# Performance work log

Measured on AMD Instinct MI355X. Metric: run time of the kernel, lower is better.

Reference implementation:

```python
"""Hybrid bidirectional encoder layer with parallel head groups (Hymba-style).

Each layer: sandwich-RMSNorm around (a) a token-mixing sub-layer whose single combined
input projection feeds two parallel head groups, differential attention with symmetric
ALiBi (4 heads) and bidirectional chunked gated linear attention (GLA, 4 heads), whose
normalised head outputs are concatenated into one output projection; (b) a gated MLP
with a centred depthwise width-3 convolution on the gate branch before GELU; then (c) a
per-layer input embedding projected to D_MODEL, RMS-normalised and gated by a sigmoid of
the residual stream.

Inputs : x_prompt (BATCH, SEQ, D_MODEL), x_sample (DEC_BATCH, DEC_SEQ, D_MODEL),
         p_prompt (DEPTH, BATCH, SEQ, 256), p_sample (DEPTH, DEC_BATCH, DEC_SEQ, 256),
         per-layer weights stacked on a leading DEPTH axis.
Outputs: (y_prompt (BATCH, SEQ, D_MODEL), y_sample (DEC_BATCH, DEC_SEQ, D_MODEL)).
"""
import math
import jax, jax.numpy as jnp
from jax import lax

D_MODEL = 1024
BATCH = 16
SEQ = 2048
DEPTH = 1
DEC_BATCH = 1
DEC_SEQ = 16384

PLE_DIM = 256
DA_HEADS = 4
DA_QK_DIM = 64
DA_V_DIM = 2 * DA_QK_DIM
DA_WIDTH = DA_HEADS * DA_V_DIM
GLA_HEADS = 4
GLA_DK = 64
GLA_DV = 128
GLA_WIDTH = GLA_HEADS * GLA_DV
GLA_GATE_RANK = 16
GLA_GATE_NORM = 16.0
GLA_CHUNK = 64
MIX_WIDTH = DA_WIDTH + GLA_WIDTH
D_FF = 4 * D_MODEL
CONV_WIDTH = 3
Q_BLOCK = 128
NORM_EPS = 1e-6

IN_SPLITS = (DA_HEADS * 2 * DA_QK_DIM,
             DA_HEADS * 2 * DA_QK_DIM,
             DA_WIDTH,
             GLA_HEADS * GLA_DK,
             GLA_HEADS * GLA_DK,
             GLA_WIDTH,
             GLA_WIDTH,
             GLA_GATE_RANK,
             GLA_GATE_RANK)
IN_WIDTH = sum(IN_SPLITS)


def _split_points():
    pts, acc = [], 0
    for w in IN_SPLITS[:-1]:
        acc += w
        pts.append(acc)
    return pts


def rmsnorm(x, g):
    xf = x.astype(jnp.float32)
    y = xf * lax.rsqrt(jnp.mean(xf * xf, axis=-1, keepdims=True) + NORM_EPS)
    return (y * g.astype(jnp.float32)).astype(x.dtype)


def alibi_slopes(n):
    return jnp.asarray([2.0 ** (-8.0 * (h + 1) / n) for h in range(n)], jnp.float32)


def diff_attention(q, k, v, lam):
    """q,k: (B,S,H,2,d); v: (B,S,H,2d); lam scalar. Bidirectional, symmetric ALiBi."""
    B, S = q.shape[0], q.shape[1]
    nblk = S // Q_BLOCK
    scale = DA_QK_DIM ** -0.5
    slopes = alibi_slopes(DA_HEADS)
    kpos = jnp.arange(S, dtype=jnp.float32)
    qb = q.reshape(B, nblk, Q_BLOCK, DA_HEADS, 2, DA_QK_DIM).transpose(1, 0, 2, 3, 4, 5)

    def block(args):
        qi, blk = args
        qpos = (blk * Q_BLOCK + jnp.arange(Q_BLOCK)).astype(jnp.float32)
        dist = jnp.abs(qpos[:, None] - kpos[None, :])
        bias = -slopes[:, None, None] * dist[None]
        s = jnp.einsum('bqhmd,bkhmd->bhmqk', qi, k).astype(jnp.float32) * scale
        a = jax.nn.softmax(s + bias[None, :, None], axis=-1)
        w = a[:, :, 0] - lam * a[:, :, 1]
        return jnp.einsum('bhqk,bkhe->bqhe', w.astype(v.dtype), v)

    out = lax.map(block, (qb, jnp.arange(nblk)))
    return out.transpose(1, 0, 2, 3, 4).reshape(B, S, DA_HEADS, DA_V_DIM)


def gla_direction(q, k, v, g, include_diag):
    """Chunked GLA along increasing positions.
    q,k,g: (B,S,H,dk) (g = log decay, <=0), v: (B,S,H,dv) -> (B,S,H,dv) float32.
    S_t = diag(alpha_t) S_{t-1} + k_t v_t^T ; o_t = q_t S_t (or q_t alpha_t S_{t-1} if exclusive)."""
    B, S, H, dk = q.shape
    dv = v.shape[-1]
    C = GLA_CHUNK
    N = S // C
    f32 = jnp.float32
    qc = q.astype(f32).reshape(B, N, C, H, dk)
    kc = k.astype(f32).reshape(B, N, C, H, dk)
    vc = v.astype(f32).reshape(B, N, C, H, dv)
    gc = g.astype(f32).reshape(B, N, C, H, dk)
    b = jnp.cumsum(gc, axis=2)
    b_last = b[:, :, -1]
    q_t = qc * jnp.exp(b)
    k_t = kc * jnp.exp(-b)
    k_end = kc * jnp.exp(b_last[:, :, None] - b)
    mask = jnp.tril(jnp.ones((C, C), dtype=bool), 0 if include_diag else -1)
    att = jnp.where(mask, jnp.einsum('bnchd,bnshd->bnhcs', q_t, k_t), 0.0)
    o_intra = jnp.einsum('bnhcs,bnshe->bnche', att, vc)
    kv = jnp.einsum('bnshd,bnshe->nbhde', k_end, vc)
    decay = jnp.exp(b_last).transpose(1, 0, 2, 3)

    def step(state, inp):
        kv_n, dec_n = inp
        return dec_n[..., None] * state + kv_n, state

    s0 = jnp.zeros((B, H, dk, dv), f32)
    _, s_prev = lax.scan(step, s0, (kv, decay))
    o_inter = jnp.einsum('bnchd,nbhde->bnche', q_t, s_prev)
    return (o_intra + o_inter).reshape(B, S, H, dv)


def dwconv3(u, w, b):
    """Centred depthwise conv over positions, zero padded. u: (B,S,C), w: (3,C), b: (C,)."""
    up = jnp.pad(u, ((0, 0), (1, 1), (0, 0)))
    return up[:, :-2] * w[0] + up[:, 1:-1] * w[1] + up[:, 2:] * w[2] + b


def encoder_layer(x, p, lam_init, pre_mix_g, w_in, da_lq1, da_lk1, da_lq2, da_lk2,
                  da_norm_g, gla_w_gate_f, gla_b_gate_f, gla_w_gate_b, gla_b_gate_b,
                  gla_norm_g, w_out, post_mix_g, pre_ffn_g, w_ffn_up, ffn_conv_w,
                  ffn_conv_b, w_ffn_down, post_ffn_g, w_ple_gate, b_ple_gate,
                  w_ple_proj, ple_norm_g):
    B, S, _ = x.shape
    h = rmsnorm(x, pre_mix_g)
    proj = h @ w_in
    (da_q, da_k, da_v, gq, gk, gv, gr, lr_f, lr_b) = jnp.split(proj, _split_points(), axis=-1)

    lam = (jnp.exp(jnp.sum(da_lq1.astype(jnp.float32) * da_lk1.astype(jnp.float32)))
           - jnp.exp(jnp.sum(da_lq2.astype(jnp.float32) * da_lk2.astype(jnp.float32)))
           + lam_init)
    da = diff_attention(da_q.reshape(B, S, DA_HEADS, 2, DA_QK_DIM),
                        da_k.reshape(B, S, DA_HEADS, 2, DA_QK_DIM),
                        da_v.reshape(B, S, DA_HEADS, DA_V_DIM), lam)
    da = rmsnorm(da, da_norm_g) * (1.0 - lam_init)

    q = (gq * GLA_DK ** -0.5).reshape(B, S, GLA_HEADS, GLA_DK)
    k = gk.reshape(B, S, GLA_HEADS, GLA_DK)
    v = gv.reshape(B, S, GLA_HEADS, GLA_DV)
    g_f = (jax.nn.log_sigmoid((lr_f @ gla_w_gate_f + gla_b_gate_f).astype(jnp.float32))
           / GLA_GATE_NORM).reshape(B, S, GLA_HEADS, GLA_DK)
    g_b = (jax.nn.log_sigmoid((lr_b @ gla_w_gate_b + gla_b_gate_b).astype(jnp.float32))
           / GLA_GATE_NORM).reshape(B, S, GLA_HEADS, GLA_DK)
    o_f = gla_direction(q, k, v, g_f, True)
    o_b = jnp.flip(gla_direction(jnp.flip(q, 1), jnp.flip(k, 1), jnp.flip(v, 1),
                                 jnp.flip(g_b, 1), False), 1)
    gla = rmsnorm((o_f + o_b).astype(x.dtype), gla_norm_g)
    gla = gla * jax.nn.silu(gr.reshape(B, S, GLA_HEADS, GLA_DV))

    mix = jnp.concatenate([da.reshape(B, S, DA_WIDTH).astype(x.dtype),
                           gla.reshape(B, S, GLA_WIDTH).astype(x.dtype)], axis=-1) @ w_out
    x = x + rmsnorm(mix, post_mix_g)

    h = rmsnorm(x, pre_ffn_g)
    gate, up = jnp.split(h @ w_ffn_up, 2, axis=-1)
    act = jax.nn.gelu(dwconv3(gate, ffn_conv_w, ffn_conv_b)) * up
    x = x + rmsnorm(act @ w_ffn_down, post_ffn_g)

    e = rmsnorm(p.astype(x.dtype) @ w_ple_proj, ple_norm_g)
    x = x + jax.nn.sigmoid(x @ w_ple_gate + b_ple_gate) * e
    return x


def setup_inputs(seed: int = 0) -> dict:
    key = jax.random.key(seed)
    ks = iter(jax.random.split(key, 40))
    f32 = jnp.float32

    def nrm(shape, scale):
        return jax.random.normal(next(ks), shape, f32) * scale

    def gain(n):
        return 1.0 + nrm((DEPTH, n), 0.02)

    L = DEPTH
    return {
        'x_prompt': nrm((BATCH, SEQ, D_MODEL), 1.0),
        'x_sample': nrm((DEC_BATCH, DEC_SEQ, D_MODEL), 1.0),
        'p_prompt': nrm((DEPTH, BATCH, SEQ, PLE_DIM), 1.0),
        'p_sample': nrm((DEPTH, DEC_BATCH, DEC_SEQ, PLE_DIM), 1.0),
        'pre_mix_g': gain(D_MODEL),
        'w_in': nrm((L, D_MODEL, IN_WIDTH), D_MODEL ** -0.5),
        'da_lq1': nrm((L, DA_QK_DIM), 0.1),
        'da_lk1': nrm((L, DA_QK_DIM), 0.1),
        'da_lq2': nrm((L, DA_QK_DIM), 0.1),
        'da_lk2': nrm((L, DA_QK_DIM), 0.1),
        'da_norm_g': gain(DA_V_DIM),
        'gla_w_gate_f': nrm((L, GLA_GATE_RANK, GLA_HEADS * GLA_DK), GLA_GATE_RANK ** -0.5),
        'gla_b_gate_f': nrm((L, GLA_HEADS * GLA_DK), 0.1),
        'gla_w_gate_b': nrm((L, GLA_GATE_RANK, GLA_HEADS * GLA_DK), GLA_GATE_RANK ** -0.5),
        'gla_b_gate_b': nrm((L, GLA_HEADS * GLA_DK), 0.1),
        'gla_norm_g': gain(GLA_DV),
        'w_out': nrm((L, MIX_WIDTH, D_MODEL), MIX_WIDTH ** -0.5),
        'post_mix_g': gain(D_MODEL),
        'pre_ffn_g': gain(D_MODEL),
        'w_ffn_up': nrm((L, D_MODEL, 2 * D_FF), D_MODEL ** -0.5),
        'ffn_conv_w': nrm((L, CONV_WIDTH, D_FF), CONV_WIDTH ** -0.5),
        'ffn_conv_b': nrm((L, D_FF), 0.01),
        'w_ffn_down': nrm((L, D_FF, D_MODEL), D_FF ** -0.5),
        'post_ffn_g': gain(D_MODEL),
        'w_ple_gate': nrm((L, D_MODEL, D_MODEL), D_MODEL ** -0.5),
        'b_ple_gate': nrm((L, D_MODEL), 0.01),
        'w_ple_proj': nrm((L, PLE_DIM, D_MODEL), PLE_DIM ** -0.5),
        'ple_norm_g': gain(D_MODEL),
    }


def reference(x_prompt, x_sample, p_prompt, p_sample, pre_mix_g, w_in, da_lq1, da_lk1,
              da_lq2, da_lk2, da_norm_g, gla_w_gate_f, gla_b_gate_f, gla_w_gate_b,
              gla_b_gate_b, gla_norm_g, w_out, post_mix_g, pre_ffn_g, w_ffn_up,
              ffn_conv_w, ffn_conv_b, w_ffn_down, post_ffn_g, w_ple_gate, b_ple_gate,
              w_ple_proj, ple_norm_g):
    def trunk(x, p):
        for l in range(DEPTH):
            lam_init = 0.8 - 0.6 * math.exp(-0.3 * l)
            x = encoder_layer(x, p[l], lam_init, pre_mix_g[l], w_in[l], da_lq1[l],
                              da_lk1[l], da_lq2[l], da_lk2[l], da_norm_g[l],
                              gla_w_gate_f[l], gla_b_gate_f[l], gla_w_gate_b[l],
                              gla_b_gate_b[l], gla_norm_g[l], w_out[l], post_mix_g[l],
                              pre_ffn_g[l], w_ffn_up[l], ffn_conv_w[l], ffn_conv_b[l],
                              w_ffn_down[l], post_ffn_g[l], w_ple_gate[l], b_ple_gate[l],
                              w_ple_proj[l], ple_norm_g[l])
        return x

    y_prompt = trunk(x_prompt, p_prompt)
    y_sample = trunk(x_sample, p_sample)
    return (y_prompt, y_sample)
```

## Files before the change

### kernel.hip

```cpp
#include <hip/hip_runtime.h>
#include <hip/hip_cooperative_groups.h>
#include <cstdio>
#include <cstdint>
namespace cg = cooperative_groups;
namespace pg8 {
#define PG8_LAS __attribute__((address_space(3)))
typedef unsigned short bf16_t;
typedef short bf16x8 __attribute__((ext_vector_type(8)));
typedef float f32x4 __attribute__((ext_vector_type(4)));
typedef unsigned u32x4 __attribute__((ext_vector_type(4)));
constexpr int BM = 256, BK = 64, HALF = 128, HTB = HALF * BK * 2  , STAGE_BYTES = 8 * HTB, NXCD = 8, WGM = 8;

__host__ __device__ __forceinline__ int lds_byte(int r, int c) { const int st = (r >> 4) * 2 + (c >> 5), rr = r & 15, cc = c & 31, ob = rr * 64 + cc * 2; return st * 1024 + (ob ^ (((ob >> 9) & 1) << 5)); }
__host__ __device__ __forceinline__ void stage_rc(int b, int& R, int& C) { const int st = b / 1024, sb = b % 1024, swz = sb ^ (((sb >> 9) & 1) << 5); R = (st >> 1) * 16 + swz / 64; C = (st & 1) * 32 + (swz % 64) / 2; }
__host__ __device__ __forceinline__ int perm32(int rho) { const int n = rho >> 4, i = rho & 15; return 8 * (i >> 2) + 4 * n + (i & 3); }

struct Unit { int pm, pn; };
struct Gemm { const bf16_t* A; const bf16_t* Bt; int M, N, K; };

struct StaticOrder {
    int nM, nN, nwg, G, c;
    __host__ __device__ void init(int M, int N, int G_, int c_) { nM = M / BM; nN = N / BM; nwg = nM * nN; G = G_; c = c_; }
    __host__ __device__ bool next(int i, Unit& u) const {
        const long L = (long)i * G + c; if (L >= nwg) return false;
// ... 199 lines not shown
constexpr int LDP = 3328;
constexpr int C_DAQ = 0, C_DAK = 512, C_DAV = 1024, C_GQ = 1536, C_GK = 1792, C_GV = 2048, C_GR = 2560, C_LRF = 3072, C_LRB = 3088;
constexpr int DFF = 4096, NFIXROWS = 1536, NMAINT = MROWS / 256, NGRP = MROWS / 128;
constexpr float EPS = 1e-6f;
constexpr int NCHUNK = MROWS / 64;
constexpr size_t MiB = 1u << 20;
constexpr size_t WS_CTL = 0, WS_WUP = 1 * MiB, WS_WDOWN = 17 * MiB, WS_H = 25 * MiB, WS_ACT = 127 * MiB, WS_END = 511 * MiB;
constexpr size_t WS_PROJ = WS_ACT, WS_WIN = 439 * MiB, WS_WOUT = 446 * MiB, WS_DEC = 448 * MiB, WS_MIX = WS_ACT;
constexpr size_t WS_X2B = WS_ACT, WS_PB = 223 * MiB, WS_WGATE = 247 * MiB, WS_WPROJ = 249 * MiB, WS_GOUT = 250 * MiB, WS_EOUT = 346 * MiB;
constexpr size_t WS_WGT = 65536;
constexpr int CW_QCTR = 0, CW_LAM = 64, CW_NORM = 128, CW_BAR = 1024;
constexpr int CTL_ZERO_BYTES = 32768;
constexpr int RING_BYTES = 131072, MISC_OFF = RING_BYTES, LDS_BYTES = 147456;
constexpr int NWAVES = 8;

#define LAS __attribute__((address_space(3)))
typedef unsigned short bf16;
typedef unsigned v4u __attribute__((ext_vector_type(4)));
typedef unsigned v2u __attribute__((ext_vector_type(2)));
typedef float f32x4 __attribute__((ext_vector_type(4)));
typedef short bf16x8 __attribute__((ext_vector_type(8)));
typedef short s16x4 __attribute__((ext_vector_type(4)));
typedef float f32x16 __attribute__((ext_vector_type(16)));

__device__ __forceinline__ unsigned f2bf(float f) { unsigned u = __builtin_bit_cast(unsigned, f); return (u + 0x7fffu + ((u >> 16) & 1u)) >> 16; }
__device__ __forceinline__ unsigned pk2(float lo, float hi) { return f2bf(lo) | (f2bf(hi) << 16); }
__device__ __forceinline__ float bf2f(unsigned short b) { return __builtin_bit_cast(float, (unsigned)b << 16); }
__device__ __forceinline__ float bflo(unsigned w) { return __builtin_bit_cast(float, w << 16); }
__device__ __forceinline__ float bfhi(unsigned w) { return __builtin_bit_cast(float, w & 0xffff0000u); }
#define DPPF(v, ctrl, rmask) __builtin_bit_cast(float, __builtin_amdgcn_update_dpp(0, __builtin_bit_cast(int, (float)(v)), ctrl, rmask, 0xf, false))
__device__ __forceinline__ float wave_sum(float v) {
    v += DPPF(v, 0xB1, 0xf); v += DPPF(v, 0x4E, 0xf); v += DPPF(v, 0x141, 0xf); v += DPPF(v, 0x140, 0xf);
    v += DPPF(v, 0x142, 0xa); v += DPPF(v, 0x143, 0xc);
    return __builtin_bit_cast(float, __builtin_amdgcn_readlane(__builtin_bit_cast(int, v), 63));
}
__device__ __forceinline__ int crow(int r, int hi) { return (r & 3) + 8 * (r >> 2) + 4 * hi; }

struct Args {
    const float* in[28]; float* out; unsigned char* ws;
};

__device__ __forceinline__ void transpose_item(const float* W, int K, int N, bf16* WT, int k0, int n0src, int n0dst, LAS float* scr, int lane) {
#pragma unroll 8
    for (int i = 0; i < 32; ++i) { const int kk = 2 * i + (lane >> 5); scr[kk * 33 + (lane & 31)] = __builtin_nontemporal_load(W + (size_t)(k0 + kk) * N + n0src + (lane & 31)); }
    asm volatile("s_waitcnt lgkmcnt(0)" ::: "memory");
    const int c = lane & 7;
#pragma unroll
    for (int j = 0; j < 4; ++j) { const int n = (lane >> 3) + 8 * j; const LAS float* s = scr + (8 * c) * 33 + n;
        v4u o; o.x = pk2(s[0 * 33], s[1 * 33]); o.y = pk2(s[2 * 33], s[3 * 33]); o.z = pk2(s[4 * 33], s[5 * 33]); o.w = pk2(s[6 * 33], s[7 * 33]);
        *(v4u*)(WT + (size_t)(n0dst + n) * K + k0 + 8 * c) = o; }
    asm volatile("s_waitcnt lgkmcnt(0)" ::: "memory");
}
__device__ __forceinline__ const float* xrow_ptr(const Args& a, int row) { return row < NPROMPT ? a.in[0] + (size_t)row * DM : a.in[1] + (size_t)(row - NPROMPT) * DM; }
__device__ __forceinline__ const float* prow_ptr(const Args& a, int row) { return row < NPROMPT ? a.in[2] + (size_t)row * 256 : a.in[3] + (size_t)(row - NPROMPT) * 256; }

namespace da {
constexpr int SHM_V = 16384, SHM_K = 16384;
constexpr float THRL = 0.0f;
#define KSWZ(row, colB) ((row) * 256 + ((colB) ^ (((row) & 7) << 4)))
#define SBAR() __builtin_amdgcn_sched_barrier(0)
__device__ __forceinline__ unsigned cvtpk(float lo, float hi) { unsigned r; asm volatile("v_cvt_pk_bf16_f32 %0, %1, %2" : "=v"(r) : "v"(lo), "v"(hi)); return r; }
#define PK4(P, BASE, OUT) do { unsigned a0 = cvtpk(P[BASE + 0], P[BASE + 1]), a1 = cvtpk(P[BASE + 2], P[BASE + 3]);   \
    unsigned b0 = cvtpk(P[BASE + 4], P[BASE + 5]), b1 = cvtpk(P[BASE + 6], P[BASE + 7]);                              \
    auto r0 = __builtin_amdgcn_permlane32_swap(a0, b0, false, false); auto r1 = __builtin_amdgcn_permlane32_swap(a1, b1, false, false); \
    v4u w = {r0[0], r1[0], r0[1], r1[1]}; OUT = *reinterpret_cast<bf16x8*>(&w); } while (0)
__device__ __forceinline__ void sc_init(f32x16& p0, f32x16& p1, float dq, float nsl2, float m_ref, int side) {
  if (side != 0) { const float sg = (float)side; const float base0 = fmaf(sg * nsl2, dq, -m_ref), base1 = base0 - sg * 32.f * nsl2;
#pragma unroll
    for (int r = 0; r < 16; ++r) { const float c = -sg * nsl2 * (float)((r & 3) + 8 * (r >> 2)); p0[r] = base0 + c; p1[r] = base1 + c; }
  } else {
#pragma unroll
    for (int r = 0; r < 16; ++r) { const float kv = (float)((r & 3) + 8 * (r >> 2)); const float d0 = dq - kv, d1 = d0 - 32.f;
      p0[r] = fmaf(nsl2, __builtin_fabsf(d0), -m_ref); p1[r] = fmaf(nsl2, __builtin_fabsf(d1), -m_ref); }
  }
}
#define KFRAG(d0, which) (*reinterpret_cast<const bf16x8*>(Ks + KSWZ((which) * 32 + r32, (cbase + (d0) * 16 + hi * 8) * 2)))
__device__ __forceinline__ void qk_only(f32x16& p0, f32x16& p1, const char* Ks, const bf16x8* qr, int r32, int hi, int cbase) {
#pragma unroll
  for (int d0 = 0; d0 < 4; ++d0) { const bf16x8 b0 = KFRAG(d0, 0), b1 = KFRAG(d0, 1);
    p0 = __builtin_amdgcn_mfma_f32_32x32x16_bf16(b0, qr[d0], p0, 0, 0, 0); p1 = __builtin_amdgcn_mfma_f32_32x32x16_bf16(b1, qr[d0], p1, 0, 0, 0); }
}
__device__ __forceinline__ void qk_fin(f32x16& n0, f32x16& n1, const char* Ks, const bf16x8* qr, int r32, int hi, int cbase,
                                       const f32x16& q0, const f32x16& q1, float& l_reg, bf16x8& pa0, bf16x8& pa1, bf16x8& pa2, bf16x8& pa3) {
  bf16x8 ka0 = KFRAG(0, 0), ka1 = KFRAG(0, 1), kb0 = KFRAG(1, 0), kb1 = KFRAG(1, 1); float ps = 0.f;
  n0 = __builtin_amdgcn_mfma_f32_32x32x16_bf16(ka0, qr[0], n0, 0, 0, 0); n1 = __builtin_amdgcn_mfma_f32_32x32x16_bf16(ka1, qr[0], n1, 0, 0, 0);
  ka0 = KFRAG(2, 0); ka1 = KFRAG(2, 1);
#pragma unroll
  for (int r = 0; r < 8; ++r) ps += q0[r];
  PK4(q0, 0, pa0); asm volatile("" : "+v"(pa0), "+v"(ps)); SBAR();
  n0 = __builtin_amdgcn_mfma_f32_32x32x16_bf16(kb0, qr[1], n0, 0, 0, 0); n1 = __builtin_amdgcn_mfma_f32_32x32x16_bf16(kb1, qr[1], n1, 0, 0, 0);
  kb0 = KFRAG(3, 0); kb1 = KFRAG(3, 1);
#pragma unroll
  for (int r = 8; r < 16; ++r) ps += q0[r];
  PK4(q0, 8, pa1); asm volatile("" : "+v"(pa1), "+v"(ps)); SBAR();
  n0 = __builtin_amdgcn_mfma_f32_32x32x16_bf16(ka0, qr[2], n0, 0, 0, 0); n1 = __builtin_amdgcn_mfma_f32_32x32x16_bf16(ka1, qr[2], n1, 0, 0, 0);
#pragma unroll
  for (int r = 0; r < 8; ++r) ps += q1[r];
  PK4(q1, 0, pa2); asm volatile("" : "+v"(pa2), "+v"(ps)); SBAR();
  n0 = __builtin_amdgcn_mfma_f32_32x32x16_bf16(kb0, qr[3], n0, 0, 0, 0); n1 = __builtin_amdgcn_mfma_f32_32x32x16_bf16(kb1, qr[3], n1, 0, 0, 0);
#pragma unroll
  for (int r = 8; r < 16; ++r) ps += q1[r];
  PK4(q1, 8, pa3);
  { auto rr = __builtin_amdgcn_permlane32_swap(__float_as_uint(ps), __float_as_uint(ps), false, false); ps = __uint_as_float(rr[0]) + __uint_as_float(rr[1]); }
  l_reg += ps; SBAR();
}
__device__ __forceinline__ void fin_only(const f32x16& q0, const f32x16& q1, float& l_reg, bf16x8& pa0, bf16x8& pa1, bf16x8& pa2, bf16x8& pa3) {
  float ps = 0.f;
#pragma unroll
  for (int r = 0; r < 16; ++r) ps += q0[r];
#pragma unroll
  for (int r = 0; r < 16; ++r) ps += q1[r];
  { auto rr = __builtin_amdgcn_permlane32_swap(__float_as_uint(ps), __float_as_uint(ps), false, false); ps = __uint_as_float(rr[0]) + __uint_as_float(rr[1]); }
  l_reg += ps; PK4(q0, 0, pa0); PK4(q0, 8, pa1); PK4(q1, 0, pa2); PK4(q1, 8, pa3);
}
__device__ __forceinline__ int v_st(int k, int c) { const int kk = (k & ~0xC) | ((k & 4) << 1) | ((k & 8) >> 1); return ((kk >> 3) * 4 + (c >> 5)) * 512 + ((kk & 7) * 32 + (c & 31)) * 2; }
__device__ __forceinline__ int v_rd_base(int lane) { return ((lane & 3) << 3) | (((lane >> 2) & 3) << 6) | (((lane >> 4) & 1) << 5) | (((lane >> 5) & 1) << 8); }
constexpr int v_rd_off(int d0, int ks, int half) { return d0 * 512 + ks * 4096 + half * 2048; }
template <int OFF> __device__ __forceinline__ s16x4 tr_read(int vb) {
  s16x4 r; asm volatile("ds_read_b64_tr_b16 %0, %1 offset:%2" : "=&v"(r) : "v"(vb), "i"(OFF) : "memory"); return r;
}
template <int D0> __device__ __forceinline__ void pv_one(f32x16& od, int vb, bf16x8 pa0, bf16x8 pa1, bf16x8 pa2, bf16x8 pa3) {
  const s16x4 l0 = tr_read<v_rd_off(D0, 0, 0)>(vb), h0 = tr_read<v_rd_off(D0, 0, 1)>(vb), l1 = tr_read<v_rd_off(D0, 1, 0)>(vb), h1 = tr_read<v_rd_off(D0, 1, 1)>(vb);
  const s16x4 l2 = tr_read<v_rd_off(D0, 2, 0)>(vb), h2 = tr_read<v_rd_off(D0, 2, 1)>(vb), l3 = tr_read<v_rd_off(D0, 3, 0)>(vb), h3 = tr_read<v_rd_off(D0, 3, 1)>(vb);
  asm volatile("s_waitcnt lgkmcnt(0)" ::: "memory"); SBAR();
#define PK(L, H) (bf16x8){L[0], L[1], L[2], L[3], H[0], H[1], H[2], H[3]}
  od = __builtin_amdgcn_mfma_f32_32x32x16_bf16(pa0, PK(l0, h0), od, 0, 0, 0);
  od = __builtin_amdgcn_mfma_f32_32x32x16_bf16(pa1, PK(l1, h1), od, 0, 0, 0);
  od = __builtin_amdgcn_mfma_f32_32x32x16_bf16(pa2, PK(l2, h2), od, 0, 0, 0);
  od = __builtin_amdgcn_mfma_f32_32x32x16_bf16(pa3, PK(l3, h3), od, 0, 0, 0);
#undef PK
}
__device__ __forceinline__ void pv_exp(f32x16* o, int vb, bf16x8 pa0, bf16x8 pa1, bf16x8 pa2, bf16x8 pa3, f32x16& n0, f32x16& n1) {
  pv_one<0>(o[0], vb, pa0, pa1, pa2, pa3);
#pragma unroll
  for (int r = 0; r < 8; ++r) n0[r] = __builtin_amdgcn_exp2f(n0[r]);
  asm volatile("" : "+v"(n0)); SBAR(); pv_one<1>(o[1], vb, pa0, pa1, pa2, pa3);
#pragma unroll
  for (int r = 8; r < 16; ++r) n0[r] = __builtin_amdgcn_exp2f(n0[r]);
  asm volatile("" : "+v"(n0)); SBAR(); pv_one<2>(o[2], vb, pa0, pa1, pa2, pa3);
#pragma unroll
  for (int r = 0; r < 8; ++r) n1[r] = __builtin_amdgcn_exp2f(n1[r]);
  asm volatile("" : "+v"(n1)); SBAR(); pv_one<3>(o[3], vb, pa0, pa1, pa2, pa3);
#pragma unroll
  for (int r = 8; r < 16; ++r) n1[r] = __builtin_amdgcn_exp2f(n1[r]);
  asm volatile("" : "+v"(n1)); SBAR();
}
__device__ __forceinline__ void pv_d0(f32x16* o, int vb, bf16x8 pa0, bf16x8 pa1, bf16x8 pa2, bf16x8 pa3) {
  pv_one<0>(o[0], vb, pa0, pa1, pa2, pa3); pv_one<1>(o[1], vb, pa0, pa1, pa2, pa3); pv_one<2>(o[2], vb, pa0, pa1, pa2, pa3); pv_one<3>(o[3], vb, pa0, pa1, pa2, pa3);
}
__device__ __forceinline__ void attn_unit(const bf16* __restrict__ P, bf16* __restrict__ MIXIN, const float* __restrict__ gn, int seq0, int h, int q0, int nt, float kmax0, float kmax1, float slope, float lam, char* lds) {
  int tid_ = threadIdx.x; asm volatile("" : "+v"(tid_)); const int tid = tid_, wid = tid >> 6, lane = tid & 63, r32 = lane & 31, hi = lane >> 5, mp = wid >> 2, wq = wid & 3;
  char* V_lds = lds; char* K_lds = lds + 3 * SHM_V;
  float* ws = (float*)(lds + 3 * SHM_V + 3 * SHM_K) + wid * 64; float* li_l = ws; float* al_l = ws + 32;
  float l_reg = 0; f32x16 o[4] = {}; bf16x8 qr[4];
  const int qpos = q0 + wq * 32 + r32;
  const bf16* Qw = P + (size_t)(seq0 + qpos) * LDP + C_DAQ + h * 128 + mp * 64 + hi * 8;
#pragma unroll
  for (int d0 = 0; d0 < 4; ++d0) qr[d0] = *reinterpret_cast<const bf16x8*>(Qw + d0 * 16);
  const bf16* Kh = P + (size_t)seq0 * LDP + C_DAK + h * 128;
  int t0, t1; float m_reg;
  { const bf16* Kw = Kh + (size_t)qpos * LDP + mp * 64 + hi * 8; float qn = 0.f, sd = 0.f;
#pragma unroll
    for (int d0 = 0; d0 < 4; ++d0) { const bf16x8 kf = *reinterpret_cast<const bf16x8*>(Kw + d0 * 16);
#pragma unroll
      for (int e = 0; e < 8; ++e) { const float qv = bf2f((unsigned short)qr[d0][e]), kv = bf2f((unsigned short)kf[e]); qn += qv * qv; sd += qv * kv; } }
    qn += __shfl_xor(qn, 32); sd += __shfl_xor(sd, 32);
    const float ub = sqrtf(qn) * (mp ? kmax1 : kmax0) * 1.0001f;
    m_reg = fminf(ub, sd + 60.f);
    float bnd = ub - sd;
    bnd = fmaxf(bnd, __shfl_xor(bnd, 1)); bnd = fmaxf(bnd, __shfl_xor(bnd, 2)); bnd = fmaxf(bnd, __shfl_xor(bnd, 4)); bnd = fmaxf(bnd, __shfl_xor(bnd, 8)); bnd = fmaxf(bnd, __shfl_xor(bnd, 16));
    float* wsb = (float*)(lds + 3 * SHM_V + 3 * SHM_K);
    if (lane == 0) wsb[wid] = bnd;
    __syncthreads();
    float B = wsb[0];
#pragma unroll
    for (int w = 1; w < 8; ++w) B = fmaxf(B, wsb[w]);
    const float Wf = fminf((B + 24.f * 1.4426950408889634f) / (slope * 1.4426950408889634f) + 1.f, 1.0e6f); const int Wi = (int)Wf;
    const int lo = q0 - Wi, hi_ = q0 + 127 + Wi;
    t0 = lo > 0 ? (lo >> 6) : 0; t1 = (hi_ >> 6) + 1; if (t1 > nt) t1 = nt;
    if ((t1 - t0) & 1) { if (t0 > 0) --t0; else ++t1; }
    __syncthreads(); }
  const bf16* Vh = P + (size_t)seq0 * LDP + C_DAV + h * 128;
  const int sr = tid >> 4, sc = (tid & 15) * 8, vst0 = v_st(sr, sc), vst1 = v_st(32 + sr, sc);
  const int vb0 = (int)(uintptr_t)V_lds + v_rd_base(lane);
  const float nsl2 = -slope * 1.4426950408889634f;
  const float dqb = (float)(qpos - 4 * hi);
  const int cbase = mp * 64;
  const int jlo_ = q0 >> 6, jhi_ = (q0 + 127) >> 6;
  bf16x8 vsA0, vsA1, ksA0, ksA1;
#define SLOADA(k0) do { vsA0 = *(const bf16x8*)(&Vh[(size_t)((k0) + sr) * LDP + sc]); vsA1 = *(const bf16x8*)(&Vh[(size_t)((k0) + 32 + sr) * LDP + sc]); \
    ksA0 = *(const bf16x8*)(&Kh[(size_t)((k0) + sr) * LDP + sc]); ksA1 = *(const bf16x8*)(&Kh[(size_t)((k0) + 32 + sr) * LDP + sc]); } while (0)
#define SLOADB(k0) do { vsB0 = *(const bf16x8*)(&Vh[(size_t)((k0) + sr) * LDP + sc]); vsB1 = *(const bf16x8*)(&Vh[(size_t)((k0) + 32 + sr) * LDP + sc]); \
    ksB0 = *(const bf16x8*)(&Kh[(size_t)((k0) + sr) * LDP + sc]); ksB1 = *(const bf16x8*)(&Kh[(size_t)((k0) + 32 + sr) * LDP + sc]); } while (0)
#define SWRITEA(b) do { *(bf16x8*)(V_lds + (b) * SHM_V + vst0) = vsA0; *(bf16x8*)(V_lds + (b) * SHM_V + vst1) = vsA1; const int kc = sc * 2; \
    *(bf16x8*)(K_lds + (b) * SHM_K + KSWZ(sr, kc)) = ksA0; *(bf16x8*)(K_lds + (b) * SHM_K + KSWZ(32 + sr, kc)) = ksA1; } while (0)
#define SWRITEB(b) do { *(bf16x8*)(V_lds + (b) * SHM_V + vst0) = vsB0; *(bf16x8*)(V_lds + (b) * SHM_V + vst1) = vsB1; const int kc = sc * 2; \
    *(bf16x8*)(K_lds + (b) * SHM_K + KSWZ(sr, kc)) = ksB0; *(bf16x8*)(K_lds + (b) * SHM_K + KSWZ(32 + sr, kc)) = ksB1; } while (0)
#define SWAIT() asm volatile("s_waitcnt vmcnt(4)" ::: "memory")
#define RESC(a) do { if (__any((a) < 1.f)) { if (hi == 0) al_l[r32] = (a); asm volatile("s_waitcnt lgkmcnt(0)" ::: "memory"); \
    _Pragma("unroll") for (int d = 0; d < 4; ++d) _Pragma("unroll") for (int r = 0; r < 16; ++r) o[d][r] *= al_l[crow(r, hi)]; } } while (0)
#define DQ(j) (dqb - 64.f * (float)(j))
#define SIDE(j) (((j) < jlo_) ? 1 : (((j) > jhi_) ? -1 : 0))
  f32x16 pA0, pA1, pB0, pB1; bf16x8 pa0, pa1, pa2, pa3;
  SLOADA(t0 * 64); asm volatile("s_waitcnt vmcnt(0)" ::: "memory"); SWRITEA(0); __syncthreads();
  SLOADA((t0 + 1) * 64);
  sc_init(pA0, pA1, DQ(t0), nsl2, m_reg, SIDE(t0)); qk_only(pA0, pA1, K_lds, qr, r32, hi, cbase);
#pragma unroll
  for (int r = 0; r < 16; ++r) { pA0[r] = __builtin_amdgcn_exp2f(pA0[r]); pA1[r] = __builtin_amdgcn_exp2f(pA1[r]); }
  asm volatile("s_waitcnt vmcnt(0)" ::: "memory"); SWRITEA(1); __syncthreads();
  int slp = 0, slc = 1, sln = 2;
  for (int j = t0 + 1; j + 1 < t1; j += 2) {
    SLOADA((j + 1) * 64); SBAR();
    sc_init(pB0, pB1, DQ(j), nsl2, m_reg, SIDE(j)); SBAR();
    qk_fin(pB0, pB1, K_lds + slc * SHM_K, qr, r32, hi, cbase, pA0, pA1, l_reg, pa0, pa1, pa2, pa3);
    pv_exp(o, vb0 + slp * SHM_V, pa0, pa1, pa2, pa3, pB0, pB1);
    asm volatile("s_waitcnt vmcnt(0)" ::: "memory"); SWRITEA(sln); __syncthreads();
    { const int t_ = slp; slp = slc; slc = sln; sln = t_; }
    if (j + 2 < t1) SLOADA((j + 2) * 64); SBAR();
    sc_init(pA0, pA1, DQ(j + 1), nsl2, m_reg, SIDE(j + 1)); SBAR();
    qk_fin(pA0, pA1, K_lds + slc * SHM_K, qr, r32, hi, cbase, pB0, pB1, l_reg, pa0, pa1, pa2, pa3);
    pv_exp(o, vb0 + slp * SHM_V, pa0, pa1, pa2, pa3, pA0, pA1);
    if (j + 2 < t1) { asm volatile("s_waitcnt vmcnt(0)" ::: "memory"); SWRITEA(sln); } __syncthreads();
    { const int t_ = slp; slp = slc; slc = sln; sln = t_; }
  }
  sc_init(pB0, pB1, DQ(t1 - 1), nsl2, m_reg, SIDE(t1 - 1)); SBAR();
  qk_fin(pB0, pB1, K_lds + slc * SHM_K, qr, r32, hi, cbase, pA0, pA1, l_reg, pa0, pa1, pa2, pa3);
  pv_exp(o, vb0 + slp * SHM_V, pa0, pa1, pa2, pa3, pB0, pB1);
  fin_only(pB0, pB1, l_reg, pa0, pa1, pa2, pa3); SBAR();
  pv_d0(o, vb0 + slc * SHM_V, pa0, pa1, pa2, pa3);
  int tide_ = threadIdx.x; asm volatile("" : "+v"(tide_)); const int lanee = tide_ & 63, r32e = lanee & 31, hie = lanee >> 5, wide = tide_ >> 6, wqe = wide & 3, mpe = wide >> 2;
  if (hie == 0) li_l[r32e] = l_reg; asm volatile("s_waitcnt lgkmcnt(0)" ::: "memory");
  float rli[16];
#pragma unroll
  for (int r = 0; r < 16; ++r) rli[r] = __builtin_amdgcn_rcpf(li_l[crow(r, hie)]);
  asm volatile("s_waitcnt vmcnt(0)" ::: "memory");
  __syncthreads();
  float* X = (float*)lds;
  if (mpe == 1) {
#pragma unroll
    for (int d0 = 0; d0 < 4; ++d0)
#pragma unroll
      for (int r = 0; r < 16; ++r) X[(wqe * 64 + d0 * 16 + r) * 64 + lanee] = o[d0][r] * rli[r] * lam;
  }
  __syncthreads();
  if (mpe == 0) {
    float g4[4];
#pragma unroll
    for (int d0 = 0; d0 < 4; ++d0) g4[d0] = gn[d0 * 32 + r32e] * 0.8f;
#pragma unroll
    for (int d0 = 0; d0 < 4; ++d0)
#pragma unroll
      for (int r = 0; r < 16; ++r) o[d0][r] = o[d0][r] * rli[r] - X[(wqe * 64 + d0 * 16 + r) * 64 + lanee];
    bf16* Ow = MIXIN + (size_t)(seq0 + q0 + wqe * 32) * DM + h * 128 + r32e;
#pragma unroll
    for (int r = 0; r < 16; ++r) {
      float ss = o[0][r] * o[0][r] + o[1][r] * o[1][r] + o[2][r] * o[2][r] + o[3][r] * o[3][r];
      ss += __shfl_xor(ss, 1); ss += __shfl_xor(ss, 2); ss += __shfl_xor(ss, 4); ss += __shfl_xor(ss, 8); ss += __shfl_xor(ss, 16);
      const float sc_ = 1.0f / sqrtf(ss * (1.0f / 128.0f) + EPS);
      const int orow = crow(r, hie);
#pragma unroll
      for (int d0 = 0; d0 < 4; ++d0) Ow[(size_t)orow * DM + d0 * 32] = (bf16)f2bf(o[d0][r] * sc_ * g4[d0]);
    }
  }
  __syncthreads();
#undef SLOADA
#undef SLOADB
#undef SWRITEA
#undef SWRITEB
#undef SWAIT
#undef RESC
#undef DQ
#undef SIDE
}
}

namespace gla {
#define LBAR() do { asm volatile("s_waitcnt lgkmcnt(0)" ::: "memory"); __builtin_amdgcn_s_barrier(); asm volatile("" ::: "memory"); } while (0)
constexpr int GS = 68;
constexpr int VS = 272;
constexpr int ST72 = 72;
constexpr int L_BD = 0, L_ATTF = 0, L_ATTB = 9216, L_V = 34816, L_SF = 52224, L_SB = 69632, L_QTF = 87040, L_QTB = 96256, L_KTF = 105472, L_KTB = 114688, L_RS = 123904;
typedef LAS const char* lcp;
typedef short v4i16_t __attribute__((ext_vector_type(4)));
__device__ __forceinline__ bf16x8 frag(lcp base, int row0, int k0, int lane) { return *(LAS const bf16x8*)(base + ((row0 + (lane & 31)) * ST72 + k0 + 8 * (lane >> 5)) * 2); }
__device__ __forceinline__ s16x4 tr4(lcp p) { return __builtin_bit_cast(s16x4, __builtin_amdgcn_ds_read_tr16_b64_v4i16((LAS v4i16_t*)p)); }
__device__ __forceinline__ bf16x8 trfrag(lcp base, int rs, int k0, int n0, int lane) {
  const int g = lane >> 4, r = (lane & 15) >> 2, c = lane & 3;
  lcp p = base + (k0 + 8 * (g >> 1) + r) * rs + (n0 + 16 * (g & 1) + 4 * c) * 2;
  const s16x4 lo = tr4(p), hi = tr4(p + 4 * rs);
  return (bf16x8){lo[0], lo[1], lo[2], lo[3], hi[0], hi[1], hi[2], hi[3]};
}
__device__ __forceinline__ float logsig(float z) { return fminf(z, 0.f) - __logf(1.0f + __expf(-__builtin_fabsf(z))); }
struct GPre { v4u kk, qq; v4u vv[4]; v4u sfv[4], sbv[4]; bf16x8 lr0, lr1, wb; float bias; unsigned short grv[16]; };
template <bool G3>
__device__ __forceinline__ void load_pre(GPre& R, const bf16* __restrict__ P, const Args& a, const bf16* __restrict__ WGT, const bf16* __restrict__ STATE, int n, int h) {
  int tid_ = threadIdx.x; asm volatile("" : "+v"(tid_)); const int tid = tid_, lane = tid & 63, wid = __builtin_amdgcn_readfirstlane(tid >> 6), r32 = lane & 31, hi = lane >> 5, row0 = n * 64, s = tid >> 3, dg = tid & 7;
  R.kk = *(const v4u*)(P + (size_t)(row0 + s) * LDP + C_GK + h * 64 + dg * 8);
  if (G3) { R.qq = *(const v4u*)(P + (size_t)(row0 + s) * LDP + C_GQ + h * 64 + dg * 8);
    const int ct_ = wid >> 2, et_ = wid & 3;
#pragma unroll
    for (int r = 0; r < 16; ++r) R.grv[r] = P[(size_t)(row0 + 32 * ct_ + crow(r, hi)) * LDP + C_GR + h * 128 + 32 * et_ + r32]; }
  if (wid < 4) { const int dir = wid >> 1, dt = wid & 1, c = h * 64 + 32 * dt + r32;
    R.wb = *(const bf16x8*)(WGT + ((size_t)dir * 256 + c) * 16 + 8 * hi); R.bias = (dir ? a.in[14] : a.in[12])[c];
    R.lr0 = *(const bf16x8*)(P + (size_t)(row0 + r32) * LDP + (dir ? C_LRB : C_LRF) + 8 * hi); R.lr1 = *(const bf16x8*)(P + (size_t)(row0 + 32 + r32) * LDP + (dir ? C_LRB : C_LRF) + 8 * hi);
  } else { const int t = tid - 256, s2 = t >> 2, part = t & 3;
    { const v4u* src = (const v4u*)(P + (size_t)(row0 + s2) * LDP + C_GV + h * 128 + part * 32); R.vv[0] = src[0]; R.vv[1] = src[1]; R.vv[2] = src[2]; R.vv[3] = src[3]; }
    if (G3) { const v4u* sf = (const v4u*)(STATE + ((size_t)(0 * NCHUNK + n) * 4 + h) * 8192 + s2 * 128 + part * 32); const v4u* sb = (const v4u*)(STATE + ((size_t)(1 * NCHUNK + n) * 4 + h) * 8192 + s2 * 128 + part * 32);
#pragma unroll
      for (int i = 0; i < 4; ++i) { R.sfv[i] = sf[i]; R.sbv[i] = sb[i]; } }
  }
}
template <bool WITH_S>
// ... 405 lines not shown
```

Baseline: 2.721 ms.

## Double-buffer attention K/V LDS and software-pipeline PV transpose reads

The P·V step in the attention unit now issues the transposed LDS reads for the next 32-column block before running the MFMAs on the current one, so LDS latency overlaps matrix math. The K/V shared-memory ring drops from three buffers to two fixed slots, with an extra block barrier before each refill. This cuts LDS footprint, which may allow higher occupancy, at the cost of more synchronisation and higher register pressure from the extra fragment registers.

```diff
diff --git a/kernel.hip b/kernel.hip
--- a/kernel.hip
+++ b/kernel.hip
@@ -353,28 +353,43 @@
   od = __builtin_amdgcn_mfma_f32_32x32x16_bf16(pa3, PK(l3, h3), od, 0, 0, 0);
 #undef PK
 }
+#define RD8(D0, L, H) do { L[0] = tr_read<v_rd_off(D0, 0, 0)>(vb); H[0] = tr_read<v_rd_off(D0, 0, 1)>(vb); L[1] = tr_read<v_rd_off(D0, 1, 0)>(vb); H[1] = tr_read<v_rd_off(D0, 1, 1)>(vb); \
+    L[2] = tr_read<v_rd_off(D0, 2, 0)>(vb); H[2] = tr_read<v_rd_off(D0, 2, 1)>(vb); L[3] = tr_read<v_rd_off(D0, 3, 0)>(vb); H[3] = tr_read<v_rd_off(D0, 3, 1)>(vb); } while (0)
+#define PKV(L, H, k) (bf16x8){L[k][0], L[k][1], L[k][2], L[k][3], H[k][0], H[k][1], H[k][2], H[k][3]}
+#define MM4(OD, L, H) do { OD = __builtin_amdgcn_mfma_f32_32x32x16_bf16(pa0, PKV(L, H, 0), OD, 0, 0, 0); OD = __builtin_amdgcn_mfma_f32_32x32x16_bf16(pa1, PKV(L, H, 1), OD, 0, 0, 0); \
+    OD = __builtin_amdgcn_mfma_f32_32x32x16_bf16(pa2, PKV(L, H, 2), OD, 0, 0, 0); OD = __builtin_amdgcn_mfma_f32_32x32x16_bf16(pa3, PKV(L, H, 3), OD, 0, 0, 0); } while (0)
+#define LWAIT() do { asm volatile("s_waitcnt lgkmcnt(0)" ::: "memory"); SBAR(); } while (0)
 __device__ __forceinline__ void pv_exp(f32x16* o, int vb, bf16x8 pa0, bf16x8 pa1, bf16x8 pa2, bf16x8 pa3, f32x16& n0, f32x16& n1) {
-  pv_one<0>(o[0], vb, pa0, pa1, pa2, pa3);
+  s16x4 lA[4], hA[4], lB[4], hB[4];
+  RD8(0, lA, hA); LWAIT();
+  RD8(1, lB, hB); MM4(o[0], lA, hA);
 #pragma unroll
   for (int r = 0; r < 8; ++r) n0[r] = __builtin_amdgcn_exp2f(n0[r]);
-  asm volatile("" : "+v"(n0)); SBAR(); pv_one<1>(o[1], vb, pa0, pa1, pa2, pa3);
+  asm volatile("" : "+v"(n0)); LWAIT();
+  RD8(2, lA, hA); MM4(o[1], lB, hB);
 #pragma unroll
   for (int r = 8; r < 16; ++r) n0[r] = __builtin_amdgcn_exp2f(n0[r]);
-  asm volatile("" : "+v"(n0)); SBAR(); pv_one<2>(o[2], vb, pa0, pa1, pa2, pa3);
+  asm volatile("" : "+v"(n0)); LWAIT();
+  RD8(3, lB, hB); MM4(o[2], lA, hA);
 #pragma unroll
   for (int r = 0; r < 8; ++r) n1[r] = __builtin_amdgcn_exp2f(n1[r]);
-  asm volatile("" : "+v"(n1)); SBAR(); pv_one<3>(o[3], vb, pa0, pa1, pa2, pa3);
+  asm volatile("" : "+v"(n1)); LWAIT();
+  MM4(o[3], lB, hB);
 #pragma unroll
   for (int r = 8; r < 16; ++r) n1[r] = __builtin_amdgcn_exp2f(n1[r]);
   asm volatile("" : "+v"(n1)); SBAR();
 }
+#undef RD8
+#undef PKV
+#undef MM4
+#undef LWAIT
 __device__ __forceinline__ void pv_d0(f32x16* o, int vb, bf16x8 pa0, bf16x8 pa1, bf16x8 pa2, bf16x8 pa3) {
   pv_one<0>(o[0], vb, pa0, pa1, pa2, pa3); pv_one<1>(o[1], vb, pa0, pa1, pa2, pa3); pv_one<2>(o[2], vb, pa0, pa1, pa2, pa3); pv_one<3>(o[3], vb, pa0, pa1, pa2, pa3);
 }
 __device__ __forceinline__ void attn_unit(const bf16* __restrict__ P, bf16* __restrict__ MIXIN, const float* __restrict__ gn, int seq0, int h, int q0, int nt, float kmax0, float kmax1, float slope, float lam, char* lds) {
   int tid_ = threadIdx.x; asm volatile("" : "+v"(tid_)); const int tid = tid_, wid = tid >> 6, lane = tid & 63, r32 = lane & 31, hi = lane >> 5, mp = wid >> 2, wq = wid & 3;
-  char* V_lds = lds; char* K_lds = lds + 3 * SHM_V;
-  float* ws = (float*)(lds + 3 * SHM_V + 3 * SHM_K) + wid * 64; float* li_l = ws; float* al_l = ws + 32;
+  char* V_lds = lds; char* K_lds = lds + 2 * SHM_V;
+  float* ws = (float*)(lds + 2 * SHM_V + 2 * SHM_K) + wid * 64; float* li_l = ws; float* al_l = ws + 32;
   float l_reg = 0; f32x16 o[4] = {}; bf16x8 qr[4];
   const int qpos = q0 + wq * 32 + r32;
   const bf16* Qw = P + (size_t)(seq0 + qpos) * LDP + C_DAQ + h * 128 + mp * 64 + hi * 8;
@@ -392,7 +407,7 @@
     m_reg = fminf(ub, sd + 60.f);
     float bnd = ub - sd;
     bnd = fmaxf(bnd, __shfl_xor(bnd, 1)); bnd = fmaxf(bnd, __shfl_xor(bnd, 2)); bnd = fmaxf(bnd, __shfl_xor(bnd, 4)); bnd = fmaxf(bnd, __shfl_xor(bnd, 8)); bnd = fmaxf(bnd, __shfl_xor(bnd, 16));
-    float* wsb = (float*)(lds + 3 * SHM_V + 3 * SHM_K);
+    float* wsb = (float*)(lds + 2 * SHM_V + 2 * SHM_K);
     if (lane == 0) wsb[wid] = bnd;
     __syncthreads();
     float B = wsb[0];
@@ -431,26 +446,23 @@
 #pragma unroll
   for (int r = 0; r < 16; ++r) { pA0[r] = __builtin_amdgcn_exp2f(pA0[r]); pA1[r] = __builtin_amdgcn_exp2f(pA1[r]); }
   asm volatile("s_waitcnt vmcnt(0)" ::: "memory"); SWRITEA(1); __syncthreads();
-  int slp = 0, slc = 1, sln = 2;
   for (int j = t0 + 1; j + 1 < t1; j += 2) {
     SLOADA((j + 1) * 64); SBAR();
     sc_init(pB0, pB1, DQ(j), nsl2, m_reg, SIDE(j)); SBAR();
-    qk_fin(pB0, pB1, K_lds + slc * SHM_K, qr, r32, hi, cbase, pA0, pA1, l_reg, pa0, pa1, pa2, pa3);
-    pv_exp(o, vb0 + slp * SHM_V, pa0, pa1, pa2, pa3, pB0, pB1);
-    asm volatile("s_waitcnt vmcnt(0)" ::: "memory"); SWRITEA(sln); __syncthreads();
-    { const int t_ = slp; slp = slc; slc = sln; sln = t_; }
+    qk_fin(pB0, pB1, K_lds + SHM_K, qr, r32, hi, cbase, pA0, pA1, l_reg, pa0, pa1, pa2, pa3);
+    pv_exp(o, vb0, pa0, pa1, pa2, pa3, pB0, pB1);
+    __syncthreads(); asm volatile("s_waitcnt vmcnt(0)" ::: "memory"); SWRITEA(0); __syncthreads();
     if (j + 2 < t1) SLOADA((j + 2) * 64); SBAR();
     sc_init(pA0, pA1, DQ(j + 1), nsl2, m_reg, SIDE(j + 1)); SBAR();
-    qk_fin(pA0, pA1, K_lds + slc * SHM_K, qr, r32, hi, cbase, pB0, pB1, l_reg, pa0, pa1, pa2, pa3);
-    pv_exp(o, vb0 + slp * SHM_V, pa0, pa1, pa2, pa3, pA0, pA1);
-    if (j + 2 < t1) { asm volatile("s_waitcnt vmcnt(0)" ::: "memory"); SWRITEA(sln); } __syncthreads();
-    { const int t_ = slp; slp = slc; slc = sln; sln = t_; }
+    qk_fin(pA0, pA1, K_lds, qr, r32, hi, cbase, pB0, pB1, l_reg, pa0, pa1, pa2, pa3);
+    pv_exp(o, vb0 + SHM_V, pa0, pa1, pa2, pa3, pA0, pA1);
+    __syncthreads(); if (j + 2 < t1) { asm volatile("s_waitcnt vmcnt(0)" ::: "memory"); SWRITEA(1); } __syncthreads();
   }
   sc_init(pB0, pB1, DQ(t1 - 1), nsl2, m_reg, SIDE(t1 - 1)); SBAR();
-  qk_fin(pB0, pB1, K_lds + slc * SHM_K, qr, r32, hi, cbase, pA0, pA1, l_reg, pa0, pa1, pa2, pa3);
-  pv_exp(o, vb0 + slp * SHM_V, pa0, pa1, pa2, pa3, pB0, pB1);
+  qk_fin(pB0, pB1, K_lds + SHM_K, qr, r32, hi, cbase, pA0, pA1, l_reg, pa0, pa1, pa2, pa3);
+  pv_exp(o, vb0, pa0, pa1, pa2, pa3, pB0, pB1);
   fin_only(pB0, pB1, l_reg, pa0, pa1, pa2, pa3); SBAR();
-  pv_d0(o, vb0 + slc * SHM_V, pa0, pa1, pa2, pa3);
+  pv_d0(o, vb0 + SHM_V, pa0, pa1, pa2, pa3);
   int tide_ = threadIdx.x; asm volatile("" : "+v"(tide_)); const int lanee = tide_ & 63, r32e = lanee & 31, hie = lanee >> 5, wide = tide_ >> 6, wqe = wide & 3, mpe = wide >> 2;
   if (hie == 0) li_l[r32e] = l_reg; asm volatile("s_waitcnt lgkmcnt(0)" ::: "memory");
   float rli[16];
```

Measured after the change: 2.692 ms. Within noise of the previous version (-1.1%).

## Switch attention K/V staging from triple-buffered LDS to double-buffered with two register stages

Applied to the files above, without the earlier changes.

The differential-attention inner loop now keeps two LDS buffers for K/V instead of three. Prefetching moves into two alternating register sets (A/B) that load two tiles ahead, with an extra barrier before each LDS write-back. K fragments in qk_fin are now loaded just before each MFMA rather than two steps ahead. The aim is to cut LDS footprint and register pressure, possibly raising occupancy, at the cost of extra barriers and shorter latency hiding for the LDS reads.

```diff
diff --git a/kernel.hip b/kernel.hip
--- a/kernel.hip
+++ b/kernel.hip
@@ -305,22 +305,20 @@
 }
 __device__ __forceinline__ void qk_fin(f32x16& n0, f32x16& n1, const char* Ks, const bf16x8* qr, int r32, int hi, int cbase,
                                        const f32x16& q0, const f32x16& q1, float& l_reg, bf16x8& pa0, bf16x8& pa1, bf16x8& pa2, bf16x8& pa3) {
-  bf16x8 ka0 = KFRAG(0, 0), ka1 = KFRAG(0, 1), kb0 = KFRAG(1, 0), kb1 = KFRAG(1, 1); float ps = 0.f;
-  n0 = __builtin_amdgcn_mfma_f32_32x32x16_bf16(ka0, qr[0], n0, 0, 0, 0); n1 = __builtin_amdgcn_mfma_f32_32x32x16_bf16(ka1, qr[0], n1, 0, 0, 0);
-  ka0 = KFRAG(2, 0); ka1 = KFRAG(2, 1);
+  float ps = 0.f;
+  { const bf16x8 k0 = KFRAG(0, 0), k1 = KFRAG(0, 1); n0 = __builtin_amdgcn_mfma_f32_32x32x16_bf16(k0, qr[0], n0, 0, 0, 0); n1 = __builtin_amdgcn_mfma_f32_32x32x16_bf16(k1, qr[0], n1, 0, 0, 0); }
 #pragma unroll
   for (int r = 0; r < 8; ++r) ps += q0[r];
   PK4(q0, 0, pa0); asm volatile("" : "+v"(pa0), "+v"(ps)); SBAR();
-  n0 = __builtin_amdgcn_mfma_f32_32x32x16_bf16(kb0, qr[1], n0, 0, 0, 0); n1 = __builtin_amdgcn_mfma_f32_32x32x16_bf16(kb1, qr[1], n1, 0, 0, 0);
-  kb0 = KFRAG(3, 0); kb1 = KFRAG(3, 1);
+  { const bf16x8 k0 = KFRAG(1, 0), k1 = KFRAG(1, 1); n0 = __builtin_amdgcn_mfma_f32_32x32x16_bf16(k0, qr[1], n0, 0, 0, 0); n1 = __builtin_amdgcn_mfma_f32_32x32x16_bf16(k1, qr[1], n1, 0, 0, 0); }
 #pragma unroll
   for (int r = 8; r < 16; ++r) ps += q0[r];
   PK4(q0, 8, pa1); asm volatile("" : "+v"(pa1), "+v"(ps)); SBAR();
-  n0 = __builtin_amdgcn_mfma_f32_32x32x16_bf16(ka0, qr[2], n0, 0, 0, 0); n1 = __builtin_amdgcn_mfma_f32_32x32x16_bf16(ka1, qr[2], n1, 0, 0, 0);
+  { const bf16x8 k0 = KFRAG(2, 0), k1 = KFRAG(2, 1); n0 = __builtin_amdgcn_mfma_f32_32x32x16_bf16(k0, qr[2], n0, 0, 0, 0); n1 = __builtin_amdgcn_mfma_f32_32x32x16_bf16(k1, qr[2], n1, 0, 0, 0); }
 #pragma unroll
   for (int r = 0; r < 8; ++r) ps += q1[r];
   PK4(q1, 0, pa2); asm volatile("" : "+v"(pa2), "+v"(ps)); SBAR();
-  n0 = __builtin_amdgcn_mfma_f32_32x32x16_bf16(kb0, qr[3], n0, 0, 0, 0); n1 = __builtin_amdgcn_mfma_f32_32x32x16_bf16(kb1, qr[3], n1, 0, 0, 0);
+  { const bf16x8 k0 = KFRAG(3, 0), k1 = KFRAG(3, 1); n0 = __builtin_amdgcn_mfma_f32_32x32x16_bf16(k0, qr[3], n0, 0, 0, 0); n1 = __builtin_amdgcn_mfma_f32_32x32x16_bf16(k1, qr[3], n1, 0, 0, 0); }
 #pragma unroll
   for (int r = 8; r < 16; ++r) ps += q1[r];
   PK4(q1, 8, pa3);
@@ -373,8 +371,8 @@
 }
 __device__ __forceinline__ void attn_unit(const bf16* __restrict__ P, bf16* __restrict__ MIXIN, const float* __restrict__ gn, int seq0, int h, int q0, int nt, float kmax0, float kmax1, float slope, float lam, char* lds) {
   int tid_ = threadIdx.x; asm volatile("" : "+v"(tid_)); const int tid = tid_, wid = tid >> 6, lane = tid & 63, r32 = lane & 31, hi = lane >> 5, mp = wid >> 2, wq = wid & 3;
-  char* V_lds = lds; char* K_lds = lds + 3 * SHM_V;
-  float* ws = (float*)(lds + 3 * SHM_V + 3 * SHM_K) + wid * 64; float* li_l = ws; float* al_l = ws + 32;
+  char* V_lds = lds; char* K_lds = lds + 2 * SHM_V;
+  float* ws = (float*)(lds + 2 * SHM_V + 2 * SHM_K) + wid * 64; float* li_l = ws; float* al_l = ws + 32;
   float l_reg = 0; f32x16 o[4] = {}; bf16x8 qr[4];
   const int qpos = q0 + wq * 32 + r32;
   const bf16* Qw = P + (size_t)(seq0 + qpos) * LDP + C_DAQ + h * 128 + mp * 64 + hi * 8;
@@ -392,7 +390,7 @@
     m_reg = fminf(ub, sd + 60.f);
     float bnd = ub - sd;
     bnd = fmaxf(bnd, __shfl_xor(bnd, 1)); bnd = fmaxf(bnd, __shfl_xor(bnd, 2)); bnd = fmaxf(bnd, __shfl_xor(bnd, 4)); bnd = fmaxf(bnd, __shfl_xor(bnd, 8)); bnd = fmaxf(bnd, __shfl_xor(bnd, 16));
-    float* wsb = (float*)(lds + 3 * SHM_V + 3 * SHM_K);
+    float* wsb = (float*)(lds + 2 * SHM_V + 2 * SHM_K);
     if (lane == 0) wsb[wid] = bnd;
     __syncthreads();
     float B = wsb[0];
@@ -410,7 +408,7 @@
   const float dqb = (float)(qpos - 4 * hi);
   const int cbase = mp * 64;
   const int jlo_ = q0 >> 6, jhi_ = (q0 + 127) >> 6;
-  bf16x8 vsA0, vsA1, ksA0, ksA1;
+  bf16x8 vsA0, vsA1, ksA0, ksA1, vsB0, vsB1, ksB0, ksB1;
 #define SLOADA(k0) do { vsA0 = *(const bf16x8*)(&Vh[(size_t)((k0) + sr) * LDP + sc]); vsA1 = *(const bf16x8*)(&Vh[(size_t)((k0) + 32 + sr) * LDP + sc]); \
     ksA0 = *(const bf16x8*)(&Kh[(size_t)((k0) + sr) * LDP + sc]); ksA1 = *(const bf16x8*)(&Kh[(size_t)((k0) + 32 + sr) * LDP + sc]); } while (0)
 #define SLOADB(k0) do { vsB0 = *(const bf16x8*)(&Vh[(size_t)((k0) + sr) * LDP + sc]); vsB1 = *(const bf16x8*)(&Vh[(size_t)((k0) + 32 + sr) * LDP + sc]); \
@@ -426,31 +424,28 @@
 #define SIDE(j) (((j) < jlo_) ? 1 : (((j) > jhi_) ? -1 : 0))
   f32x16 pA0, pA1, pB0, pB1; bf16x8 pa0, pa1, pa2, pa3;
   SLOADA(t0 * 64); asm volatile("s_waitcnt vmcnt(0)" ::: "memory"); SWRITEA(0); __syncthreads();
-  SLOADA((t0 + 1) * 64);
+  SLOADB((t0 + 1) * 64); if (t0 + 2 < t1) SLOADA((t0 + 2) * 64);
   sc_init(pA0, pA1, DQ(t0), nsl2, m_reg, SIDE(t0)); qk_only(pA0, pA1, K_lds, qr, r32, hi, cbase);
 #pragma unroll
   for (int r = 0; r < 16; ++r) { pA0[r] = __builtin_amdgcn_exp2f(pA0[r]); pA1[r] = __builtin_amdgcn_exp2f(pA1[r]); }
-  asm volatile("s_waitcnt vmcnt(0)" ::: "memory"); SWRITEA(1); __syncthreads();
-  int slp = 0, slc = 1, sln = 2;
+  SWAIT(); SWRITEB(1); __syncthreads();
   for (int j = t0 + 1; j + 1 < t1; j += 2) {
-    SLOADA((j + 1) * 64); SBAR();
+    if (j + 2 < t1) SLOADB((j + 2) * 64); SBAR();
     sc_init(pB0, pB1, DQ(j), nsl2, m_reg, SIDE(j)); SBAR();
-    qk_fin(pB0, pB1, K_lds + slc * SHM_K, qr, r32, hi, cbase, pA0, pA1, l_reg, pa0, pa1, pa2, pa3);
-    pv_exp(o, vb0 + slp * SHM_V, pa0, pa1, pa2, pa3, pB0, pB1);
-    asm volatile("s_waitcnt vmcnt(0)" ::: "memory"); SWRITEA(sln); __syncthreads();
-    { const int t_ = slp; slp = slc; slc = sln; sln = t_; }
-    if (j + 2 < t1) SLOADA((j + 2) * 64); SBAR();
+    qk_fin(pB0, pB1, K_lds + SHM_K, qr, r32, hi, cbase, pA0, pA1, l_reg, pa0, pa1, pa2, pa3);
+    pv_exp(o, vb0, pa0, pa1, pa2, pa3, pB0, pB1);
+    __syncthreads(); SWAIT(); SWRITEA(0); __syncthreads();
+    if (j + 3 < t1) SLOADA((j + 3) * 64); SBAR();
     sc_init(pA0, pA1, DQ(j + 1), nsl2, m_reg, SIDE(j + 1)); SBAR();
-    qk_fin(pA0, pA1, K_lds + slc * SHM_K, qr, r32, hi, cbase, pB0, pB1, l_reg, pa0, pa1, pa2, pa3);
-    pv_exp(o, vb0 + slp * SHM_V, pa0, pa1, pa2, pa3, pA0, pA1);
-    if (j + 2 < t1) { asm volatile("s_waitcnt vmcnt(0)" ::: "memory"); SWRITEA(sln); } __syncthreads();
-    { const int t_ = slp; slp = slc; slc = sln; sln = t_; }
+    qk_fin(pA0, pA1, K_lds, qr, r32, hi, cbase, pB0, pB1, l_reg, pa0, pa1, pa2, pa3);
+    pv_exp(o, vb0 + SHM_V, pa0, pa1, pa2, pa3, pA0, pA1);
+    __syncthreads(); SWAIT(); SWRITEB(1); __syncthreads();
   }
   sc_init(pB0, pB1, DQ(t1 - 1), nsl2, m_reg, SIDE(t1 - 1)); SBAR();
-  qk_fin(pB0, pB1, K_lds + slc * SHM_K, qr, r32, hi, cbase, pA0, pA1, l_reg, pa0, pa1, pa2, pa3);
-  pv_exp(o, vb0 + slp * SHM_V, pa0, pa1, pa2, pa3, pB0, pB1);
+  qk_fin(pB0, pB1, K_lds + SHM_K, qr, r32, hi, cbase, pA0, pA1, l_reg, pa0, pa1, pa2, pa3);
+  pv_exp(o, vb0, pa0, pa1, pa2, pa3, pB0, pB1);
   fin_only(pB0, pB1, l_reg, pa0, pa1, pa2, pa3); SBAR();
-  pv_d0(o, vb0 + slc * SHM_V, pa0, pa1, pa2, pa3);
+  pv_d0(o, vb0 + SHM_V, pa0, pa1, pa2, pa3);
   int tide_ = threadIdx.x; asm volatile("" : "+v"(tide_)); const int lanee = tide_ & 63, r32e = lanee & 31, hie = lanee >> 5, wide = tide_ >> 6, wqe = wide & 3, mpe = wide >> 2;
   if (hie == 0) li_l[r32e] = l_reg; asm volatile("s_waitcnt lgkmcnt(0)" ::: "memory");
   float rli[16];
```

New measurement: 2.671 ms, median of 2. Within noise of the previous version (-1.9%).
